# Optimization experiments

Hardware: AMD Instinct MI355X
Metric: run time of the kernel (lower is better)

The kernel has to match this reference:

```python
"""Hybrid parallel-branch decoder layer (Griffin-style gated merge of three token mixers).

Inputs:
  x         (BATCH, SEQ, D_MODEL)  residual stream
  mem       (BATCH, MEM_LEN, D_MODEL) fixed memory tokens
  positions (BATCH, SEQ) int32 absolute positions used by rotary embeddings
  per-layer parameters stacked along a leading DEPTH axis
Output:
  (BATCH, SEQ, D_MODEL)

Per layer: h = RMSNorm(x); one combined input projection of h is partitioned into
  branch A: DSA sparse attention (lightweight ReLU indexer -> top-k key gather) + SiLU gate path
  branch B: multi-head latent attention (low-rank q / kv, decoupled rotary key) + SiLU gate path
  branch M: 4-head cross-attention into the memory tokens + SiLU gate path
  three per-channel sigmoid merge gates (one per branch)
Each branch output * silu(gate path) is projected to D_MODEL, the branches are merged by
their sigmoid gates, and one output projection returns to the residual stream.
"""
import jax, jax.numpy as jnp
from jax import lax
import numpy as np

D_MODEL = 1024
BATCH = 8
SEQ = 2048
DEPTH = 1

MEM_LEN = 256
ROPE_THETA = 500000.0
EPS = 1e-6
NEG = -1e30
Q_BLOCK = 128
N_BRANCH = 3
BRANCH_WIDTH = 512
A_HEADS = 8
A_HEAD_DIM = 64
A_ROT = A_HEAD_DIM // 4
IDX_HEADS = 8
IDX_DIM = 64
TOPK_MAX = 256
B_HEADS = 8
B_NOPE = 64
B_ROPE = 32
B_VDIM = 64
B_QK = B_NOPE + B_ROPE
B_Q_RANK = 384
B_KV_RANK = 256
M_HEADS = 4
M_HEAD_DIM = 128

SPLITS = (
    A_HEADS * A_HEAD_DIM,
    A_HEADS * A_HEAD_DIM,
    A_HEADS * A_HEAD_DIM,
    IDX_HEADS * IDX_DIM,
    IDX_DIM,
    IDX_HEADS,
    BRANCH_WIDTH,
    B_Q_RANK,
    B_KV_RANK,
    B_ROPE,
    BRANCH_WIDTH,
    M_HEADS * M_HEAD_DIM,
    BRANCH_WIDTH,
    N_BRANCH * D_MODEL,
)
D_IN = (4 * A_HEADS * A_HEAD_DIM + IDX_DIM + IDX_HEADS + BRANCH_WIDTH
        + B_Q_RANK + B_KV_RANK + B_ROPE + BRANCH_WIDTH
        + M_HEADS * M_HEAD_DIM + BRANCH_WIDTH + N_BRANCH * D_MODEL)


def rms_norm(x, g):
    xf = x.astype(jnp.float32)
    y = xf * lax.rsqrt(jnp.mean(xf * xf, axis=-1, keepdims=True) + EPS)
    return (y * g.astype(jnp.float32)).astype(x.dtype)


def rope_tables(positions, rot_dim):
    inv_freq = ROPE_THETA ** (-(jnp.arange(0, rot_dim, 2, dtype=jnp.float32) / rot_dim))
    ang = positions.astype(jnp.float32)[..., None] * inv_freq
    return jnp.cos(ang), jnp.sin(ang)


def rotate(x, cos, sin):
    half = x.shape[-1] // 2
    x1 = x[..., :half].astype(jnp.float32)
    x2 = x[..., half:].astype(jnp.float32)
    return jnp.concatenate([x1 * cos - x2 * sin, x2 * cos + x1 * sin], axis=-1).astype(x.dtype)


def partial_rope(x, cos, sin):
    rd = 2 * cos.shape[-1]
    return jnp.concatenate([rotate(x[..., :rd], cos, sin), x[..., rd:]], axis=-1)


def to_blocks(t, nb):
    b = t.shape[0]
    return jnp.moveaxis(t.reshape((b, nb, Q_BLOCK) + t.shape[2:]), 1, 0)


def from_blocks(t):
    t = jnp.moveaxis(t, 0, 1)
    return t.reshape((t.shape[0], t.shape[1] * t.shape[2]) + t.shape[3:])


def dsa_attention(q, k, v, qi, ki, wi):
    """q,k,v (B,S,H,D); qi (B,S,HI,DI); ki (B,S,DI); wi (B,S,HI). Causal top-k sparse attention."""
    b, s, h, d = q.shape
    nb = s // Q_BLOCK
    topk = min(TOPK_MAX, s // 4)
    key_pos = jnp.arange(s)
    ki_f = ki.astype(jnp.float32)
    scale = d ** -0.5

    def one_block(args):
        qb, qib, wib, start = args
        q_pos = start + jnp.arange(Q_BLOCK)
        causal = key_pos[None, :] <= q_pos[:, None]
        dots = jnp.einsum('bqhc,bsc->bhqs', qib.astype(jnp.float32), ki_f) * (IDX_DIM ** -0.5)
        index = jnp.einsum('bhqs,bqh->bqs', jax.nn.relu(dots),
                           wib.astype(jnp.float32) * (IDX_HEADS ** -0.5))
        index = jnp.where(causal[None], index, NEG)
        _, idx = lax.top_k(index, topk)
        valid = idx <= q_pos[None, :, None]
        k_sel = jax.vmap(lambda kb, ib: kb[ib])(k, idx)
        v_sel = jax.vmap(lambda vb, ib: vb[ib])(v, idx)
        sc = jnp.einsum('bqhd,bqkhd->bhqk', qb, k_sel).astype(jnp.float32) * scale
        sc = jnp.where(valid[:, None], sc, NEG)
        p = jax.nn.softmax(sc, axis=-1).astype(v.dtype)
        return jnp.einsum('bhqk,bqkhd->bqhd', p, v_sel)

    starts = jnp.arange(nb) * Q_BLOCK
    out = lax.map(one_block, (to_blocks(q, nb), to_blocks(qi, nb), to_blocks(wi, nb), starts))
    return from_blocks(out)


def causal_attention(q, k, v):
    """Dense causal attention swept over 128-query blocks. q,k (B,S,H,Dq); v (B,S,H,Dv)."""
    b, s, h, dq = q.shape
    nb = s // Q_BLOCK
    key_pos = jnp.arange(s)
    scale = dq ** -0.5

    def one_block(args):
        qb, start = args
        q_pos = start + jnp.arange(Q_BLOCK)
        sc = jnp.einsum('bqhd,bkhd->bhqk', qb, k).astype(jnp.float32) * scale
        sc = jnp.where((key_pos[None, :] <= q_pos[:, None])[None, None], sc, NEG)
        p = jax.nn.softmax(sc, axis=-1).astype(v.dtype)
        return jnp.einsum('bhqk,bkhd->bqhd', p, v)

    starts = jnp.arange(nb) * Q_BLOCK
    return from_blocks(lax.map(one_block, (to_blocks(q, nb), starts)))


def setup_inputs(seed: int = 0) -> dict:
    key = jax.random.key(seed)
    ks = jax.random.split(key, 24)
    f32 = jnp.float32

    def w(k, shape, fan_in):
        return jax.random.normal(k, shape, f32) * (fan_in ** -0.5)

    def gain(k, shape):
        return 1.0 + 0.02 * jax.random.normal(k, shape, f32)

    x = jax.random.normal(ks[0], (BATCH, SEQ, D_MODEL), f32)
    mem = jax.random.normal(ks[1], (BATCH, MEM_LEN, D_MODEL), f32)
    offsets = jax.random.randint(ks[2], (BATCH, 1), 0, 4096, dtype=jnp.int32)
    positions = offsets + jnp.arange(SEQ, dtype=jnp.int32)[None, :]
    return {
        "x": x,
        "mem": mem,
        "positions": positions,
        "g_norm": gain(ks[3], (DEPTH, D_MODEL)),
        "w_in": w(ks[4], (DEPTH, D_MODEL, D_IN), D_MODEL),
        "g_qn_a": gain(ks[5], (DEPTH, A_HEAD_DIM)),
        "g_kn_a": gain(ks[6], (DEPTH, A_HEAD_DIM)),
        "g_cq": gain(ks[7], (DEPTH, B_Q_RANK)),
        "g_ckv": gain(ks[8], (DEPTH, B_KV_RANK)),
        "w_uq": w(ks[9], (DEPTH, B_Q_RANK, B_HEADS * B_QK), B_Q_RANK),
        "w_ukv": w(ks[10], (DEPTH, B_KV_RANK, B_HEADS * (B_NOPE + B_VDIM)), B_KV_RANK),
        "g_qn_b": gain(ks[11], (DEPTH, B_QK)),
        "g_kn_b": gain(ks[12], (DEPTH, B_QK)),
        "g_mem": gain(ks[13], (DEPTH, D_MODEL)),
        "w_mem_kv": w(ks[14], (DEPTH, D_MODEL, 2 * M_HEADS * M_HEAD_DIM), D_MODEL),
        "g_qn_m": gain(ks[15], (DEPTH, M_HEAD_DIM)),
        "g_kn_m": gain(ks[16], (DEPTH, M_HEAD_DIM)),
        "w_branch": w(ks[17], (DEPTH, N_BRANCH, BRANCH_WIDTH, D_MODEL), BRANCH_WIDTH),
        "w_out": w(ks[18], (DEPTH, D_MODEL, D_MODEL), D_MODEL),
    }


def reference(x, mem, positions, g_norm, w_in, g_qn_a, g_kn_a, g_cq, g_ckv, w_uq, w_ukv,
              g_qn_b, g_kn_b, g_mem, w_mem_kv, g_qn_m, g_kn_m, w_branch, w_out):
    b, s, _ = x.shape
    m_len = mem.shape[1]
    cos_a, sin_a = rope_tables(positions, A_ROT)
    cos_b, sin_b = rope_tables(positions, B_ROPE)
    split_at = [int(o) for o in np.cumsum(SPLITS)[:-1]]

    for layer in range(DEPTH):
        h = rms_norm(x, g_norm[layer])
        proj = h @ w_in[layer]
        (q_a, k_a, v_a, q_i, k_i, w_i, z_a, c_q, c_kv, k_rope, z_b, q_m, z_m,
         gate_logits) = jnp.split(proj, split_at, axis=-1)

        q_a = partial_rope(rms_norm(q_a.reshape(b, s, A_HEADS, A_HEAD_DIM), g_qn_a[layer]),
                           cos_a[:, :, None], sin_a[:, :, None])
        k_a = partial_rope(rms_norm(k_a.reshape(b, s, A_HEADS, A_HEAD_DIM), g_kn_a[layer]),
                           cos_a[:, :, None], sin_a[:, :, None])
        v_a = v_a.reshape(b, s, A_HEADS, A_HEAD_DIM)
        q_i = partial_rope(q_i.reshape(b, s, IDX_HEADS, IDX_DIM), cos_a[:, :, None], sin_a[:, :, None])
        k_i = partial_rope(k_i, cos_a, sin_a)
        o_a = dsa_attention(q_a, k_a, v_a, q_i, k_i, w_i)

        q_b = (rms_norm(c_q, g_cq[layer]) @ w_uq[layer]).reshape(b, s, B_HEADS, B_QK)
        kv_b = (rms_norm(c_kv, g_ckv[layer]) @ w_ukv[layer]).reshape(b, s, B_HEADS, B_NOPE + B_VDIM)
        k_nope, v_b = kv_b[..., :B_NOPE], kv_b[..., B_NOPE:]
        k_b = jnp.concatenate(
            [k_nope, jnp.broadcast_to(k_rope[:, :, None, :], (b, s, B_HEADS, B_ROPE))], axis=-1)
        q_b = rms_norm(q_b, g_qn_b[layer])
        k_b = rms_norm(k_b, g_kn_b[layer])
        q_b = jnp.concatenate(
            [q_b[..., :B_NOPE], rotate(q_b[..., B_NOPE:], cos_b[:, :, None], sin_b[:, :, None])], axis=-1)
        k_b = jnp.concatenate(
            [k_b[..., :B_NOPE], rotate(k_b[..., B_NOPE:], cos_b[:, :, None], sin_b[:, :, None])], axis=-1)
        o_b = causal_attention(q_b, k_b, v_b)

        kv_m = (rms_norm(mem, g_mem[layer]) @ w_mem_kv[layer]).reshape(b, m_len, 2, M_HEADS, M_HEAD_DIM)
        k_m = rms_norm(kv_m[:, :, 0], g_kn_m[layer])
        v_m = kv_m[:, :, 1]
        q_m = rms_norm(q_m.reshape(b, s, M_HEADS, M_HEAD_DIM), g_qn_m[layer])
        sc_m = jnp.einsum('bqhd,bmhd->bhqm', q_m, k_m).astype(jnp.float32) * (M_HEAD_DIM ** -0.5)
        p_m = jax.nn.softmax(sc_m, axis=-1).astype(v_m.dtype)
        o_m = jnp.einsum('bhqm,bmhd->bqhd', p_m, v_m)

        ys = jnp.stack([
            o_a.reshape(b, s, BRANCH_WIDTH) * jax.nn.silu(z_a),
            o_b.reshape(b, s, BRANCH_WIDTH) * jax.nn.silu(z_b),
            o_m.reshape(b, s, BRANCH_WIDTH) * jax.nn.silu(z_m),
        ], axis=0)
        branch = jnp.einsum('nbsw,nwd->nbsd', ys, w_branch[layer])
        gates = jax.nn.sigmoid(
            gate_logits.reshape(b, s, N_BRANCH, D_MODEL).astype(jnp.float32)).astype(x.dtype)
        merged = jnp.einsum('bsnd,nbsd->bsd', gates, branch)
        x = x + merged @ w_out[layer]
    return x
```

## Files before the change

kernel.hip:

```cpp
#include <hip/hip_runtime.h>
#include <cstdio>
#include <cstdint>
namespace pg8 {
#define PG8_LAS __attribute__((address_space(3)))
typedef unsigned short bf16_t;
typedef short bf16x8 __attribute__((ext_vector_type(8)));
typedef float f32x4 __attribute__((ext_vector_type(4)));
typedef unsigned u32x4 __attribute__((ext_vector_type(4)));
constexpr int BM = 256, BK = 64, HALF = 128, HTB = HALF * BK * 2  , STAGE_BYTES = 8 * HTB, NXCD = 8, WGM = 8;

__host__ __device__ __forceinline__ int lds_byte(int r, int c) { const int st = (r >> 4) * 2 + (c >> 5), rr = r & 15, cc = c & 31, ob = rr * 64 + cc * 2; return st * 1024 + (ob ^ (((ob >> 9) & 1) << 5)); }
__host__ __device__ __forceinline__ void stage_rc(int b, int& R, int& C) { const int st = b / 1024, sb = b % 1024, swz = sb ^ (((sb >> 9) & 1) << 5); R = (st >> 1) * 16 + swz / 64; C = (st & 1) * 32 + (swz % 64) / 2; }
__host__ __device__ __forceinline__ int perm32(int rho) { const int n = rho >> 4, i = rho & 15; return 8 * (i >> 2) + 4 * n + (i & 3); }

struct Unit { int pm, pn; };
struct Gemm { const bf16_t* A; const bf16_t* Bt; int M, N, K, lda; };

struct StaticOrder {
    int nM, nN, nwg, G, c;
    __host__ __device__ void init(int M, int N, int G_, int c_) { nM = M / BM; nN = N / BM; nwg = nM * nN; G = G_; c = c_; }
    __host__ __device__ bool next(int i, Unit& u) const {
        const long L = (long)i * G + c; if (L >= nwg) return false;
        int wgid = (int)L; { const int q = nwg / NXCD, r = nwg % NXCD, xcd = wgid % NXCD, off = wgid / NXCD; wgid = (xcd < r ? xcd * (q + 1) : r * (q + 1) + (xcd - r) * q) + off; }
        const int nig = WGM * nN, gid = wgid / nig, fm = gid * WGM, gsz = (nM - fm) < WGM ? (nM - fm) : WGM;
// ... 600 lines not shown
        const float m_new = __builtin_fmaxf(m_run, mx);
        const float alpha = __builtin_amdgcn_exp2f(m_run - m_new);
        m_run = m_new;
        float ls = 0.f;
#pragma unroll
        for (int i = 0; i < 16; ++i) { s0[i] = __builtin_amdgcn_exp2f(s0[i] - m_new); s1[i] = __builtin_amdgcn_exp2f(s1[i] - m_new); ls += s0[i] + s1[i]; }
        l_run = l_run * alpha + ls;
#pragma unroll
        for (int mt = 0; mt < NMT; ++mt)
#pragma unroll
            for (int i = 0; i < 16; ++i) o[mt][i] *= alpha;
        v4u pf[2][2];
#pragma unroll
        for (int s = 0; s < 2; ++s) {
            pf[0][s] = (v4u){pk2(s0[8 * s], s0[8 * s + 1]), pk2(s0[8 * s + 2], s0[8 * s + 3]), pk2(s0[8 * s + 4], s0[8 * s + 5]), pk2(s0[8 * s + 6], s0[8 * s + 7])};
            pf[1][s] = (v4u){pk2(s1[8 * s], s1[8 * s + 1]), pk2(s1[8 * s + 2], s1[8 * s + 3]), pk2(s1[8 * s + 4], s1[8 * s + 5]), pk2(s1[8 * s + 6], s1[8 * s + 7])};
        }
#pragma unroll
        for (int mt = 0; mt < NMT; ++mt)
#pragma unroll
            for (int p = 0; p < 2; ++p)
#pragma unroll
                for (int s = 0; s < 2; ++s) {
                    const LAS bf16* vp = Vc + (32 * mt + r) * VP + 32 * p + 16 * s + 4 * hh;
                    const s16x4 lo = *(const LAS s16x4*)(vp), hi = *(const LAS s16x4*)(vp + 8);
                    const bf16x8 a = (bf16x8){lo[0], lo[1], lo[2], lo[3], hi[0], hi[1], hi[2], hi[3]};
                    o[mt] = __builtin_amdgcn_mfma_f32_32x32x16_bf16(a, __builtin_bit_cast(bf16x8, pf[p][s]), o[mt], 0, 0, 0);
                }
        }
    }
#undef ATT_PREFETCH
    const float l_tot = half_sum(l_run);
    const float inv = 1.0f / l_tot;
    const size_t row = (size_t)(qlo + r);
#pragma unroll
    for (int mt = 0; mt < NMT; ++mt)
#pragma unroll
        for (int g4 = 0; g4 < 4; ++g4) {
            const int d = 32 * mt + 8 * g4 + 4 * hh;
            float ov[4];
#pragma unroll
            for (int i = 0; i < 4; ++i) ov[i] = o[mt][4 * g4 + i] * inv;
            if (Zb) { const v2u zw = *(const v2u*)(Zb + row * PP + d); const float z[4] = {bflo(zw.x), bfhi(zw.x), bflo(zw.y), bfhi(zw.y)};
#pragma unroll
                for (int i = 0; i < 4; ++i) ov[i] *= z[i] * __builtin_amdgcn_rcpf(1.0f + __expf(-z[i])); }
            v2u ow; ow.x = pk2(ov[0], ov[1]); ow.y = pk2(ov[2], ov[3]);
            *(v2u*)(Ob + row * PP + d) = ow;
        }
}

template <int DQK, int MODE>
__device__ __forceinline__ void attn_unit_pipe(LAS unsigned char* lds, const bf16* Qb, int qpitch, const bf16* Kb, int kpitch, const bf16* VTb, int skv,
                                               const unsigned* maskb, bf16* Ob, int q0) {
    constexpr int DV = 64, KP = DQK + 8, VP = 72, BUFE = 64 * KP + DV * VP;
    constexpr int CPR = DQK / 8, NCK = 64 * CPR, NCV = DV * 8, RK = (NCK + 511) / 512, RV = (NCV + 511) / 512, NKS = DQK / 16, NMT = DV / 32;
    static_assert(NCV == 512 && (NCK == 512 || NCK == 768), "staging map");
    int tid_ = threadIdx.x; asm volatile("" : "+v"(tid_));
    const int tid = tid_, lane = tid & 63, w = __builtin_amdgcn_readfirstlane(tid >> 6), r = lane & 31, hh = lane >> 5;
    const int NT = (q0 + 256) / 64;
    const int qlo = q0 + 32 * w;
    const int NTw = ((qlo + 31) >> 6) + 1;
    int krow[RK], kcc[RK];
#pragma unroll
    for (int i = 0; i < RK; ++i) { int c = tid + 512 * i; if (c >= NCK) c -= 256; krow[i] = c / CPR; kcc[i] = c % CPR; }
    const int vd = tid >> 3, vcc = tid & 7;
    bf16x8 qf[NKS];
    { const bf16* qrow = Qb + (size_t)(qlo + r) * qpitch + 8 * hh;
#pragma unroll
      for (int ks = 0; ks < NKS; ++ks) qf[ks] = *(const bf16x8*)(qrow + 16 * ks); }
    f32x16 o[NMT];
#pragma unroll
    for (int mt = 0; mt < NMT; ++mt)
#pragma unroll
        for (int i = 0; i < 16; ++i) o[mt][i] = 0.f;
    float m_run = NEGF, l_run = 0.f, alpha = 1.f;
    v4u kreg[2][RK], vreg[2][RV]; v2u mset[2];
    const unsigned* mrowp = MODE == 2 ? maskb + (size_t)(qlo + r) * 64 : nullptr;
#define PL_LOAD(S_, tile_) do { const int tl_ = (tile_) < NT ? (tile_) : NT - 1; \
        if (MODE == 2) { const int mt_ = (tile_) >= 2 ? ((tile_) - 2 < 32 ? (tile_) - 2 : 31) : 0; mset[S_] = *(const v2u*)(mrowp + 2 * mt_); }     \
        _Pragma("unroll") for (int i_ = 0; i_ < RK; ++i_) kreg[S_][i_] = *(const v4u*)(Kb + (size_t)(64 * tl_ + krow[i_]) * kpitch + 8 * kcc[i_]); \
        vreg[S_][0] = *(const v4u*)(VTb + (size_t)vd * skv + 64 * tl_ + 8 * vcc); } while (0)
#define PL_STAGE(S_, buf_) do { LAS bf16* Kd_ = (LAS bf16*)lds + (buf_) * BUFE; LAS bf16* Vd_ = Kd_ + 64 * KP; \
        _Pragma("unroll") for (int i_ = 0; i_ < RK; ++i_) *(LAS v4u*)(Kd_ + krow[i_] * KP + 8 * kcc[i_]) = kreg[S_][i_]; \
        *(LAS v4u*)(Vd_ + vd * VP + 8 * vcc) = vreg[S_][0]; } while (0)
#define PL_QK(t_, D0_, D1_) do { const LAS bf16* Kc_ = (const LAS bf16*)lds + ((t_) & 3) * BUFE; \
        _Pragma("unroll") for (int i_ = 0; i_ < 16; ++i_) { D0_[i_] = 0.f; D1_[i_] = 0.f; } \
        _Pragma("unroll") for (int ks_ = 0; ks_ < NKS; ++ks_) { \
            const bf16x8 a0_ = *(const LAS bf16x8*)(Kc_ + r * KP + 16 * ks_ + 8 * hh); const bf16x8 a1_ = *(const LAS bf16x8*)(Kc_ + (32 + r) * KP + 16 * ks_ + 8 * hh); \
            D0_ = __builtin_amdgcn_mfma_f32_32x32x16_bf16(a0_, qf[ks_], D0_, 0, 0, 0); D1_ = __builtin_amdgcn_mfma_f32_32x32x16_bf16(a1_, qf[ks_], D1_, 0, 0, 0); } } while (0)
#define PL_PV(t_) do { const LAS bf16* Vc_ = (const LAS bf16*)lds + ((t_) & 3) * BUFE + 64 * KP; \
        _Pragma("unroll") for (int mt_ = 0; mt_ < NMT; ++mt_) _Pragma("unroll") for (int i_ = 0; i_ < 16; ++i_) o[mt_][i_] *= alpha; \
        _Pragma("unroll") for (int mt_ = 0; mt_ < NMT; ++mt_) _Pragma("unroll") for (int p_ = 0; p_ < 2; ++p_) _Pragma("unroll") for (int s_ = 0; s_ < 2; ++s_) { \
            const LAS bf16* vp_ = Vc_ + (32 * mt_ + r) * VP + 32 * p_ + 16 * s_ + 4 * hh; \
            const s16x4 lo_ = *(const LAS s16x4*)(vp_), hi_ = *(const LAS s16x4*)(vp_ + 8); \
            const bf16x8 a_ = (bf16x8){lo_[0], lo_[1], lo_[2], lo_[3], hi_[0], hi_[1], hi_[2], hi_[3]}; \
            o[mt_] = __builtin_amdgcn_mfma_f32_32x32x16_bf16(a_, __builtin_bit_cast(bf16x8, pf[p_][s_]), o[mt_], 0, 0, 0); } } while (0)
#define PL_SOFTMAX(t_, C0_, C1_, MK_, CAUSAL_) do { \
        if (MODE == 2) { const unsigned w0_ = (MK_).x >> (4 * hh), w1_ = (MK_).y >> (4 * hh); \
            _Pragma("unroll") for (int i_ = 0; i_ < 16; ++i_) { const int bit_ = (i_ & 3) + 8 * (i_ >> 2); if (!((w0_ >> bit_) & 1u)) C0_[i_] = NEGF; if (!((w1_ >> bit_) & 1u)) C1_[i_] = NEGF; } } \
        if (CAUSAL_) { const int qg_ = qlo + r; \
            _Pragma("unroll") for (int i_ = 0; i_ < 16; ++i_) { const int key_ = 64 * (t_) + crow(i_, hh); if (key_ > qg_) C0_[i_] = NEGF; if (key_ + 32 > qg_) C1_[i_] = NEGF; } } \
        float mx_ = C0_[0]; \
        _Pragma("unroll") for (int i_ = 1; i_ < 16; ++i_) mx_ = __builtin_fmaxf(mx_, C0_[i_]); \
        _Pragma("unroll") for (int i_ = 0; i_ < 16; ++i_) mx_ = __builtin_fmaxf(mx_, C1_[i_]); \
        mx_ = half_max(mx_); \
        const float mn_ = __builtin_fmaxf(m_run, mx_); alpha = __builtin_amdgcn_exp2f(m_run - mn_); m_run = mn_; \
        float ls_ = 0.f; \
        _Pragma("unroll") for (int i_ = 0; i_ < 16; ++i_) { C0_[i_] = __builtin_amdgcn_exp2f(C0_[i_] - mn_); C1_[i_] = __builtin_amdgcn_exp2f(C1_[i_] - mn_); ls_ += C0_[i_] + C1_[i_]; } \
        l_run = l_run * alpha + ls_; \
        _Pragma("unroll") for (int s_ = 0; s_ < 2; ++s_) { \
            pf[0][s_] = (v4u){pk2(C0_[8 * s_], C0_[8 * s_ + 1]), pk2(C0_[8 * s_ + 2], C0_[8 * s_ + 3]), pk2(C0_[8 * s_ + 4], C0_[8 * s_ + 5]), pk2(C0_[8 * s_ + 6], C0_[8 * s_ + 7])}; \
            pf[1][s_] = (v4u){pk2(C1_[8 * s_], C1_[8 * s_ + 1]), pk2(C1_[8 * s_ + 2], C1_[8 * s_ + 3]), pk2(C1_[8 * s_ + 4], C1_[8 * s_ + 5]), pk2(C1_[8 * s_ + 6], C1_[8 * s_ + 7])}; } } while (0)
#define PL_IO(t_, S_) do { PL_STAGE(S_, ((t_) + 2) & 3); PL_LOAD(S_, (t_) + 4); } while (0)
#define PL_STEADY(t_, S_) do { const v2u mk_ = mset[S_]; PL_IO(t_, S_); if (MODE == 2) { asm volatile("" :: "v"(mk_.x), "v"(mk_.y)); } \
        PL_QK((t_) + 1, n0, n1); PL_PV((t_) - 1); PL_SOFTMAX(t_, c0, c1, mk_, false); c0 = n0; c1 = n1; __syncthreads(); } while (0)
#define PL_TAIL(t_, S_) do { const v2u mk_ = mset[S_]; PL_IO(t_, S_); if ((t_) >= 1) PL_PV((t_) - 1); PL_SOFTMAX(t_, c0, c1, mk_, MODE == 1); PL_PV(t_); __syncthreads(); } while (0)
    f32x16 c0, c1, n0, n1; v4u pf[2][2];
    PL_LOAD(0, 0); PL_LOAD(1, 1);
    PL_STAGE(0, 0); PL_STAGE(1, 1);
    PL_LOAD(0, 2); PL_LOAD(1, 3);
    __syncthreads();
    PL_QK(0, c0, c1);
    int t = 0;
    if (NTw >= 2) {
        { const v2u mk_ = mset[0]; PL_IO(0, 0); PL_QK(1, n0, n1); PL_SOFTMAX(0, c0, c1, mk_, false); c0 = n0; c1 = n1; __syncthreads(); }
        for (t = 1; t + 1 < NTw; ) {
            PL_STEADY(t, 1); ++t;
            if (t + 1 < NTw) { PL_STEADY(t, 0); ++t; }
        }
    }
    if (t & 1) PL_TAIL(t, 1); else PL_TAIL(t, 0);
    for (++t; t < NT; ++t) { if (t & 1) PL_IO(t, 1); else PL_IO(t, 0); __syncthreads(); }
#undef PL_LOAD
#undef PL_STAGE
#undef PL_QK
#undef PL_PV
#undef PL_SOFTMAX
#undef PL_IO
#undef PL_STEADY
#undef PL_TAIL
    const float l_tot = half_sum(l_run);
    const float inv = 1.0f / l_tot;
    const size_t row = (size_t)(qlo + r);
#pragma unroll
    for (int mt = 0; mt < NMT; ++mt)
#pragma unroll
        for (int g4 = 0; g4 < 4; ++g4) {
            const int d = 32 * mt + 8 * g4 + 4 * hh;
            v2u ow; ow.x = pk2(o[mt][4 * g4] * inv, o[mt][4 * g4 + 1] * inv); ow.y = pk2(o[mt][4 * g4 + 2] * inv, o[mt][4 * g4 + 3] * inv);
            *(v2u*)(Ob + row * PP + d) = ow;
        }
}

__device__ __forceinline__ bf16* gate_row(bf16* G0, bf16* G1, size_t row) { return row < 8192 ? G0 + row * 3072 : G1 + (row - 8192) * 3072; }
struct EpiZG {
    static constexpr bool PERM = true, AFTER_DRAIN = false;
    bf16* P; bf16* G0; bf16* G1;
    __device__ __forceinline__ void operator()(const pg8::f32x4 (&acc)[2][2][4][2], const pg8::Unit& u, int wr, int wc, int fr, int fq) const {
        const int row0 = u.pm * 256 + wr * 64 + fr, cl = wc * 32 + 8 * fq;
        const bool isz = u.pn < 4;
        const int ycol = (u.pn < 2 ? C_YA : C_YB) + (u.pn & 1) * 256, gcol = (u.pn - 4) * 256;
#pragma unroll
        for (int ai = 0; ai < 2; ++ai)
#pragma unroll
            for (int m = 0; m < 4; ++m) { const size_t row = (size_t)(row0 + ai * 128 + m * 16);
#pragma unroll
                for (int bj = 0; bj < 2; ++bj) {
                    const pg8::f32x4 v0 = acc[ai][bj][m][0], v1 = acc[ai][bj][m][1];
                    float rr[8] = {v0[0], v0[1], v0[2], v0[3], v1[0], v1[1], v1[2], v1[3]};
                    if (isz) { bf16* dst = P + row * PP + ycol + cl + bj * 128; const v4u old = *(const v4u*)dst; float yv[8]; UNPACK8(old, yv);
#pragma unroll
                        for (int e = 0; e < 8; ++e) rr[e] = yv[e] * (rr[e] * __builtin_amdgcn_rcpf(1.0f + __expf(-rr[e])));
                        *(v4u*)dst = PACK8(rr); }
                    else { bf16* dst = gate_row(G0, G1, row) + gcol + cl + bj * 128;
#pragma unroll
                        for (int e = 0; e < 8; ++e) rr[e] = __builtin_amdgcn_rcpf(1.0f + __expf(-rr[e]));
                        *(v4u*)dst = PACK8(rr); } } }
    }
};
struct EpiMerge {
    static constexpr bool PERM = true, AFTER_DRAIN = false;
    bf16* Mg; bf16* G0; bf16* G1; int nbr;
    __device__ __forceinline__ void operator()(const pg8::f32x4 (&acc)[2][2][4][2], const pg8::Unit& u, int wr, int wc, int fr, int fq) const {
        const int row0 = u.pm * 256 + wr * 64 + fr, col0 = u.pn * 256 + wc * 32 + 8 * fq;
#pragma unroll
        for (int ai = 0; ai < 2; ++ai)
#pragma unroll
            for (int m = 0; m < 4; ++m) { const size_t row = (size_t)(row0 + ai * 128 + m * 16);
#pragma unroll
                for (int bj = 0; bj < 2; ++bj) { const int col = col0 + bj * 128;
                    const v4u gwd = *(const v4u*)(gate_row(G0, G1, row) + nbr * 1024 + col);
                    float gl[8]; UNPACK8(gwd, gl);
                    const pg8::f32x4 v0 = acc[ai][bj][m][0], v1 = acc[ai][bj][m][1];
                    float rr[8] = {v0[0], v0[1], v0[2], v0[3], v1[0], v1[1], v1[2], v1[3]};
#pragma unroll
                    for (int e = 0; e < 8; ++e) rr[e] *= gl[e];
                    bf16* dst = Mg + row * 1024 + col;
                    if (nbr > 0) { const v4u old = *(const v4u*)dst; float ol[8]; UNPACK8(old, ol);
#pragma unroll
                        for (int e = 0; e < 8; ++e) rr[e] += ol[e]; }
                    *(v4u*)dst = PACK8(rr); } }
    }
};
struct EpiOut {
    static constexpr bool PERM = true, AFTER_DRAIN = false;
    const float* X; float* Out;
    __device__ __forceinline__ void operator()(const pg8::f32x4 (&acc)[2][2][4][2], const pg8::Unit& u, int wr, int wc, int fr, int fq) const {
        const int row0 = u.pm * 256 + wr * 64 + fr, col0 = u.pn * 256 + wc * 32 + 8 * fq;
#pragma unroll
        for (int ai = 0; ai < 2; ++ai)
#pragma unroll
            for (int m = 0; m < 4; ++m) { const size_t row = (size_t)(row0 + ai * 128 + m * 16);
#pragma unroll
                for (int bj = 0; bj < 2; ++bj) { const size_t p = row * 1024 + col0 + bj * 128;
                    const f32x4 x0 = *(const f32x4*)(X + p), x1 = *(const f32x4*)(X + p + 4);
                    const pg8::f32x4 a0 = acc[ai][bj][m][0], a1 = acc[ai][bj][m][1];
                    *(f32x4*)(Out + p) = (f32x4){x0[0] + a0[0], x0[1] + a0[1], x0[2] + a0[2], x0[3] + a0[3]};
                    *(f32x4*)(Out + p + 4) = (f32x4){x1[0] + a1[0], x1[1] + a1[1], x1[2] + a1[2], x1[3] + a1[3]}; } }
    }
};

#define XB_TMO      128
#define XB_XCNT(j)  (256  + 64 * (j))
#define XB_XSUB(j)  (1280 + 64 * (j))
#define XB_XGEN(j)  (2304 + 64 * (j))
#define XB_TOP      3328
#define XB_TOPGEN   3392
#define XCD_BAR_WORDS 3456
#define XB_SPIN_CAP (1u << 18)

__device__ __forceinline__ unsigned xb_ld(unsigned* p)              { return __hip_atomic_load(p, __ATOMIC_RELAXED, __HIP_MEMORY_SCOPE_AGENT); }
__device__ __forceinline__ unsigned xb_add(unsigned* p, unsigned v) { return __hip_atomic_fetch_add(p, v, __ATOMIC_RELAXED, __HIP_MEMORY_SCOPE_AGENT); }
__device__ __forceinline__ unsigned xb_xcc_id() { return (unsigned)__builtin_amdgcn_s_getreg((3 << 11) | 20) & 0xFu; }
#define XB_SPIN(cond, bar) do { unsigned _sp = 0; while (cond) { __builtin_amdgcn_s_sleep(1); \
    if ((++_sp & 255u) == 0u) { if (xb_ld(&(bar)[XB_TMO])) break; if (_sp > XB_SPIN_CAP) { atomicAdd(&(bar)[XB_TMO], 1u); break; } } } } while (0)

struct XcdBarrier {
    unsigned* bar; unsigned x;
    volatile LAS unsigned* st;
};

__device__ __forceinline__ XcdBarrier xcd_barrier_post(unsigned* bar, volatile LAS unsigned* st) {
    XcdBarrier b; b.bar = bar; b.x = xb_xcc_id(); b.st = st;
    if (threadIdx.x == 0) (void)xb_add(&bar[XB_XCNT(b.x)], 1u);
    return b;
}
__device__ __forceinline__ void xcd_barrier_complete(unsigned* bar, unsigned x, unsigned& nloc, unsigned& nx) {
    const unsigned G = gridDim.x * gridDim.y * gridDim.z;
    unsigned sum, cnt, mine, sp = 0u;
    for (;;) {
        sum = 0u; cnt = 0u; mine = 0u;
#pragma unroll
        for (unsigned j = 0; j < 16; ++j) { const unsigned c = xb_ld(&bar[XB_XCNT(j)]); sum += c; cnt += (c > 0u) ? 1u : 0u; mine = (j == x) ? c : mine; }
        if (sum == G) break;
        __builtin_amdgcn_s_sleep(1);
        if ((++sp & 255u) == 0u) { if (xb_ld(&bar[XB_TMO])) break; if (sp > XB_SPIN_CAP) { atomicAdd(&bar[XB_TMO], 1u); break; } }
    }
    nloc = mine > 0u ? mine : 1u; nx = cnt > 0u ? cnt : 1u;
}

__device__ __forceinline__ void xcd_barrier(const XcdBarrier& b) {
    asm volatile("s_waitcnt vmcnt(0)" ::: "memory");
    __syncthreads();
    if (threadIdx.x == 0) {
        unsigned* bar = b.bar;
        __builtin_amdgcn_s_waitcnt(0);
        unsigned nloc = b.st[0], nx = b.st[1];
        if (nloc == 0u) { xcd_barrier_complete(bar, b.x, nloc, nx); b.st[0] = nloc; b.st[1] = nx; }
        const unsigned old = xb_add(&bar[XB_XSUB(b.x)], 1u);
        const unsigned gen = old / nloc;
        if (old + 1u == (gen + 1u) * nloc) {
            __builtin_amdgcn_fence(__ATOMIC_RELEASE, "agent");
            asm volatile("s_waitcnt vmcnt(0)" ::: "memory");
            const unsigned og = xb_add(&bar[XB_TOP], 1u);
            const unsigned tg = og / nx;
            if (og + 1u == (tg + 1u) * nx) xb_add(&bar[XB_TOPGEN], 1u);
            else XB_SPIN(xb_ld(&bar[XB_TOPGEN]) == tg, bar);
            __builtin_amdgcn_fence(__ATOMIC_ACQUIRE, "agent");
            xb_add(&bar[XB_XGEN(b.x)], 1u);
            asm volatile("s_waitcnt vmcnt(0)" ::: "memory");
        } else {
            XB_SPIN(xb_ld(&bar[XB_XGEN(b.x)]) == gen, bar);
            __builtin_amdgcn_fence(__ATOMIC_ACQUIRE, "agent");
            asm volatile("s_waitcnt vmcnt(0)" ::: "memory");
        }
    }
    __syncthreads();
}

template <int DQK, int DV, int MODE>
__device__ __forceinline__ void att_call(bool strip, LAS unsigned char* lds, const bf16* Qb, int qpitch, const bf16* Kb, int kpitch, const bf16* VTb, int skv, const unsigned* maskb, const bf16* Zb, bf16* Ob, int q0) {
    if (ATT_STRIP != 0 && strip) attn_unit<DQK, DV, MODE, ATT_STRIP>(lds, Qb, qpitch, Kb, kpitch, VTb, skv, maskb, Zb, Ob, q0);
    else attn_unit<DQK, DV, MODE, 0>(lds, Qb, qpitch, Kb, kpitch, VTb, skv, maskb, Zb, Ob, q0);
}
struct Args { const float* in[19]; const int* pos; float* out; unsigned char* ws; };
typedef const __attribute__((address_space(4))) Args* kargs_t;
#define PHASE_BEGIN \
    kargs_t ap_ = (kargs_t)__builtin_amdgcn_kernarg_segment_ptr(); asm volatile("" : "+s"(ap_)); \
    int tid = threadIdx.x; asm volatile("" : "+v"(tid)); \
    const int lane = tid & 63, wave = __builtin_amdgcn_readfirstlane(tid >> 6), G = gridDim.x, NGW = G * 8, gw = blockIdx.x * 8 + wave; \
    unsigned char* const ws = ap_->ws; unsigned char* const dob = (unsigned char*)ap_->out; const int* const pos = ap_->pos; float* const outp = ap_->out; unsigned* const ctl = (unsigned*)(ws + WS_CTL); \
    const float* const x = ap_->in[0]; const float* const mem = ap_->in[1]; \
    const float* const g_norm = ap_->in[3]; const float* const w_in = ap_->in[4]; const float* const g_qn_a = ap_->in[5]; const float* const g_kn_a = ap_->in[6]; \
    const float* const g_cq = ap_->in[7]; const float* const g_ckv = ap_->in[8]; const float* const w_uq = ap_->in[9]; const float* const w_ukv = ap_->in[10]; \
    const float* const g_qn_b = ap_->in[11]; const float* const g_kn_b = ap_->in[12]; const float* const g_mem = ap_->in[13]; const float* const w_mem_kv = ap_->in[14]; \
    const float* const g_qn_m = ap_->in[15]; const float* const g_kn_m = ap_->in[16]; const float* const w_branch = ap_->in[17]; const float* const w_out = ap_->in[18]; \
    bf16* const WinT = (bf16*)(ws + WS_WIN); bf16* const WuqT = (bf16*)(ws + WS_WUQ); bf16* const WukvT = (bf16*)(ws + WS_WUKV); bf16* const WmemT = (bf16*)(ws + WS_WMEM); \
    bf16* const WbrT = (bf16*)(ws + WS_WBR); bf16* const WoutT = (bf16*)(ws + WS_WOUT); \
    float* const ropeA = (float*)(ws + WS_ROPEA); float* const ropeB = (float*)(ws + WS_ROPEB); \
    bf16* const MN = (bf16*)(ws + WS_MN); bf16* const KVM = (bf16*)(ws + WS_KVM); bf16* const VTM = (bf16*)(ws + WS_VTM); \
    float* const WI = (float*)(ws + WS_WI); unsigned* const MASK = (unsigned*)(ws + WS_MASK); \
    bf16* const VTA = (bf16*)(dob + DO_VTA); bf16* const VTB = (bf16*)(dob + DO_VTB); bf16* const KB = (bf16*)(dob + DO_KB); \
    bf16* const Hh = (bf16*)(ws + WS_H); bf16* const MG = (bf16*)(ws + WS_H); bf16* const QB = (bf16*)(ws + WS_QB); \
    bf16* const KVB = (bf16*)(ws + WS_KVB); bf16* const GT0 = (bf16*)(dob + DO_G0); bf16* const GT1 = (bf16*)(ws + WS_G1); bf16* const P = (bf16*)(ws + WS_P); \
    (void)lane; (void)NGW; (void)gw; (void)ctl; \
    (void)pos; (void)outp; (void)x; (void)mem; (void)g_norm; (void)w_in; (void)g_qn_a; (void)g_kn_a; (void)g_cq; (void)g_ckv; (void)w_uq; (void)w_ukv; (void)g_qn_b; (void)g_kn_b; (void)g_mem; (void)w_mem_kv; \
    (void)g_qn_m; (void)g_kn_m; (void)w_branch; (void)w_out; (void)WinT; (void)WuqT; (void)WukvT; (void)WmemT; (void)WbrT; (void)WoutT; (void)ropeA; (void)ropeB; (void)MN; (void)KVM; (void)VTM; (void)WI; (void)MASK; \
    (void)VTA; (void)VTB; (void)Hh; (void)KB; (void)QB; (void)KVB; (void)MG; (void)GT0; (void)GT1; (void)P
#define GRID_BARRIER() do { kargs_t bp_ = (kargs_t)__builtin_amdgcn_kernarg_segment_ptr(); asm volatile("" : "+s"(bp_)); \
    XcdBarrier b_; b_.bar = (unsigned*)(bp_->ws + WS_CTL) + 4096; b_.x = xb_xcc_id(); b_.st = (volatile LAS unsigned*)(lds + LDS_BYTES - 32); xcd_barrier(b_); } while (0)

__global__ void __launch_bounds__(512, 2) fwd_kernel(Args a) {
    extern __shared__ __attribute__((aligned(16))) unsigned char lds_raw[];
    LAS unsigned char* const lds = (LAS unsigned char*)lds_raw;
    volatile LAS int* const slot = (volatile LAS int*)(lds + LDS_SLOT);
    if (threadIdx.x < 16) ((LAS unsigned*)(lds + LDS_BYTES - 64))[threadIdx.x] = 0u;
    __syncthreads();
    (void)xcd_barrier_post((unsigned*)(a.ws + WS_CTL) + 4096, (volatile LAS unsigned*)(lds + LDS_BYTES - 32));

    for (int rep = 0; rep < REP_P0; ++rep) { PHASE_BEGIN;
        LAS float* scr = (LAS float*)(lds + wave * 16384);
        constexpr int I_IN = 16 * (NP / 32), I_UQ = 6 * 24, I_UKV = 4 * 32, I_MEM = 16 * 32, I_BR = 8 * 32, I_OUT = 16 * 32;
        constexpr int NITEMS = I_IN + I_UQ + I_UKV + I_MEM + 3 * I_BR + I_OUT;
        for (int it = gw; it < NITEMS; it += NGW) {
            int r = it;
            if (r < I_IN) { transpose_item<true>(w_in, 1024, DIN, NP, WinT, scr, r, lane); continue; } r -= I_IN;
            if (r < I_UQ) { transpose_item<false>(w_uq, 384, 768, 768, WuqT, scr, r, lane); continue; } r -= I_UQ;
            if (r < I_UKV) { transpose_item<false>(w_ukv, 256, 1024, 1024, WukvT, scr, r, lane); continue; } r -= I_UKV;
            if (r < I_MEM) { transpose_item<false>(w_mem_kv, 1024, 1024, 1024, WmemT, scr, r, lane); continue; } r -= I_MEM;
            if (r < 3 * I_BR) { const int nb = r / I_BR; transpose_item<false>(w_branch + (size_t)nb * 512 * 1024, 512, 1024, 1024, WbrT + (size_t)nb * 1024 * 512, scr, r % I_BR, lane); continue; } r -= 3 * I_BR;
            transpose_item<false>(w_out, 1024, 1024, 1024, WoutT, scr, r, lane);
        }
        for (int idx = blockIdx.x * 512 + tid; idx < TT * 24; idx += G * 512) {
            const int t = idx / 24, i = idx % 24; const float pf = (float)pos[t];
            if (i < 8) { const float ang = pf * INVA[i]; ropeA[t * 16 + i] = cosf(ang); ropeA[t * 16 + 8 + i] = sinf(ang); }
            else { const int j = i - 8; const float ang = pf * INVB[j]; ropeB[t * 32 + j] = cosf(ang); ropeB[t * 32 + 16 + j] = sinf(ang); }
        }
        for (int m = gw; m < NB * MEML; m += NGW) rms_row_1024(mem + (size_t)m * DM, g_mem, MN + (size_t)m * DM, lane);
        for (int rp = 0; rp < REP_PH; ++rp)
        for (int m = gw; m < TT; m += NGW) rms_row_1024(x + (size_t)m * DM, g_norm, Hh + (size_t)m * DM, lane);
    }
    GRID_BARRIER();
    for (int es = 0; es < EXTRA_SYNCS; ++es) GRID_BARRIER();

    for (int rep = 0; rep < REP_G1; ++rep) { PHASE_BEGIN;
        pg8::Gemm g{Hh, WinT, TT, PP, 1024, 1024}; pg8::StaticOrder S; S.init(TT, PP, G, (int)blockIdx.x);
        pg8::EpiBf16<0> E{P, PP, nullptr, 0, 0, 1.f};
        pg8::gemm_phase<pg8::EpiBf16<0>, pg8::StaticOrder, true, true>(lds, g, S, E);
    }
    { PHASE_BEGIN;
        pg8::Gemm g{MN, WmemT, NB * MEML, 1024, 1024, 1024}; pg8::StaticOrder S; S.init(NB * MEML, 1024, G, (int)((blockIdx.x + 64) % G));
        pg8::EpiBf16<0> E{KVM, 1024, nullptr, 0, 0, 1.f};
        pg8::gemm_phase<pg8::EpiBf16<0>, pg8::StaticOrder, true, true>(lds, g, S, E);
    }
    GRID_BARRIER();
    { PHASE_BEGIN;
        float ga[8], gk[8], gq[8], gc[8], gm[8];
#pragma unroll
        for (int j = 0; j < 8; ++j) { ga[j] = g_qn_a[8 * (lane & 7) + j]; gk[j] = g_kn_a[8 * (lane & 7) + j]; gm[j] = g_qn_m[8 * (lane & 15) + j]; gq[j] = lane < 48 ? g_cq[8 * lane + j] : 0.f; gc[j] = lane < 32 ? g_ckv[8 * lane + j] : 0.f; }
        for (int dp = 0; dp < DUMMY_POST1; ++dp)
            for (int m = gw; m < TT; m += NGW)
                post1_row(P + (size_t)m * PP, QB + (size_t)(m & 1023) * 4096, ropeA + (size_t)m * 16, ga, gk, gq, gc, gm, (float*)KVB + (size_t)m * 8, lane);
        for (int m = gw; m < TT; m += NGW)
            post1_row(P + (size_t)m * PP, P + (size_t)m * PP, ropeA + (size_t)m * 16, ga, gk, gq, gc, gm, WI + (size_t)m * 8, lane);
        for (int rt = 0; rt < REP_TR; ++rt)
        transpose_v(P, PP, C_VA, 64, 8, 64, SEQ, NB, VTA, gw, NGW, lane);
        for (int m = gw; m < NB * MEML; m += NGW) km_row(KVM + (size_t)m * 1024, g_kn_m, lane);
        for (int rt = 0; rt < REP_TR; ++rt)
        transpose_v(KVM, 1024, 512, 128, 4, 128, MEML, NB, VTM, gw, NGW, lane);
    }
    GRID_BARRIER();
    for (int rep = 0; rep < REP_G2; ++rep) { PHASE_BEGIN;
        pg8::Gemm g{P + C_CQ, WuqT, TT, 768, 384, PP}; pg8::StaticOrder S; S.init(TT, 768, G, (int)blockIdx.x);
        pg8::EpiBf16<0> E{QB, 768, nullptr, 0, 0, 1.f};
        pg8::gemm_phase<pg8::EpiBf16<0>, pg8::StaticOrder, true, true>(lds, g, S, E);
    }
    for (int rep = 0; rep < REP_G2; ++rep) { PHASE_BEGIN;
        pg8::Gemm g{P + C_CKV, WukvT, TT, 1024, 256, PP}; pg8::StaticOrder S; S.init(TT, 1024, G, (int)((blockIdx.x + 192) % G));
        pg8::EpiBf16<0> E{KVB, 1024, nullptr, 0, 0, 1.f};
        pg8::gemm_phase<pg8::EpiBf16<0>, pg8::StaticOrder, true, true>(lds, g, S, E);
    }
    for (int rep = 0; rep < REP_IDX; ++rep) { if (rep > 0) GRID_BARRIER();
        PHASE_BEGIN;
        unsigned* const q_idx = ctl + 64 * (0 + 4 * rep);
        for (;;) {
            const int u = next_unit(q_idx, slot);
            if (u >= NB * 128) break;
            const int tb = 127 - (u >> 3), bb = u & 7;
            indexer_unit((LAS float*)lds, P, WI, MASK, bb, tb);
        }
    }
    GRID_BARRIER();
    { PHASE_BEGIN;
        LAS float* scr = (LAS float*)(lds + wave * 8192);
        float gqv[12], gkv[12];
#pragma unroll
        for (int e = 0; e < 12; ++e) { gqv[e] = g_qn_b[12 * (lane & 7) + e]; gkv[e] = g_kn_b[12 * (lane & 7) + e]; }
        for (int dp = 0; dp < DUMMY_POST2; ++dp)
            for (int m = gw; m < TT; m += NGW)
                post2_row(QB + (size_t)m * 768, (bf16*)MASK + (size_t)(m & 1023) * 768, KVB + (size_t)m * 1024, P + (size_t)m * PP, (bf16*)MASK + (size_t)(1024 + (m & 1023)) * 768, ropeB + (size_t)m * 32, gqv, gkv, scr, lane);
        for (int m = gw; m < TT; m += NGW)
            post2_row(QB + (size_t)m * 768, QB + (size_t)m * 768, KVB + (size_t)m * 1024, P + (size_t)m * PP, KB + (size_t)m * 768, ropeB + (size_t)m * 32, gqv, gkv, scr, lane);
        for (int rt = 0; rt < REP_TR; ++rt)
        transpose_v(KVB, 1024, 64, 128, 8, 64, SEQ, NB, VTB, gw, NGW, lane);
    }
    GRID_BARRIER();
    for (int rep = 0; rep < REP_ATT; ++rep) { if (rep > 0) GRID_BARRIER();
        PHASE_BEGIN;
        unsigned* const q_att = ctl + 64 * (1 + 4 * rep);
        for (;;) {
            const int u = next_unit(q_att, slot);
            if (u >= 1280) break;
            if (u < 1024) {
                const int qb = 7 - (u >> 7), wi = u & 127, bh = wi & 63, bb = bh >> 3, h = bh & 7;
                const size_t r0 = (size_t)bb * SEQ;
                if (wi < 64) attn_unit_pipe<96, 1>(lds, QB + r0 * 768 + h * 96, 768, KB + r0 * 768 + h * 96, 768, VTB + (size_t)((bb * 8 + h) * 64) * SEQ, SEQ, nullptr,
                                                   P + r0 * PP + C_YB + h * 64, qb * 256);
                else attn_unit_pipe<64, 2>(lds, P + r0 * PP + C_QA + h * 64, PP, P + r0 * PP + C_KA + h * 64, PP, VTA + (size_t)((bb * 8 + h) * 64) * SEQ, SEQ, MASK + r0 * 64,
                                           P + r0 * PP + C_YA + h * 64, qb * 256);
            } else {
                const int v = u - 1024, qb = v & 7, bh = v >> 3, bb = bh >> 2, h = bh & 3;
                const size_t r0 = (size_t)bb * SEQ;
                att_call<128, 128, 0>(rep == 0 && REP_ATT > 1, lds, P + r0 * PP + C_QM + h * 128, PP, KVM + (size_t)bb * MEML * 1024 + h * 128, 1024, VTM + (size_t)((bb * 4 + h) * 128) * MEML, MEML, nullptr,
                                       P + r0 * PP + C_ZM + h * 128, P + r0 * PP + C_YM + h * 128, qb * 256);
            }
        }
    }
    GRID_BARRIER();
    for (int rep = 0; rep < 1; ++rep) { PHASE_BEGIN;
        pg8::Gemm g{Hh, WinT + (size_t)PP * 1024, TT, NZG, 1024, 1024}; pg8::StaticOrder S; S.init(TT, NZG, G, (int)blockIdx.x);
        EpiZG E{P, GT0, GT1};
        pg8::gemm_phase<EpiZG, pg8::StaticOrder, true, true>(lds, g, S, E);
    }
    GRID_BARRIER();
    for (int nbr = 0; nbr < 3 * REP_G4; ++nbr) { const int nb = nbr % 3; PHASE_BEGIN;
        pg8::Gemm g{P + (nb == 0 ? C_YA : (nb == 1 ? C_YB : C_YM)), WbrT + (size_t)nb * 1024 * 512, TT, 1024, 512, PP}; pg8::StaticOrder S; S.init(TT, 1024, G, (int)blockIdx.x);
        EpiMerge E{MG, GT0, GT1, nb};
        pg8::gemm_phase<EpiMerge, pg8::StaticOrder, true, true>(lds, g, S, E);
    }
    GRID_BARRIER();
    for (int rep = 0; rep < REP_G5; ++rep) { PHASE_BEGIN;
        pg8::Gemm g{MG, WoutT, TT, 1024, 1024, 1024}; pg8::StaticOrder S; S.init(TT, 1024, G, (int)blockIdx.x);
        EpiOut E{x, outp};
        pg8::gemm_phase<EpiOut, pg8::StaticOrder, true, true>(lds, g, S, E);
    }
}

extern "C" void kernel_launch(void* const* d_in, const int* in_sizes, int n_in, void* d_out, int out_size, void* d_ws, size_t ws_size, hipStream_t stream) {
    static int grid = 0;
    if (grid == 0) {
        if (n_in != 19 || out_size != TT * DM || ws_size < WS_END) { fprintf(stderr, "kernel_launch: unexpected problem (n_in %d, out %d, ws %zu); nothing launched\n", n_in, out_size, ws_size); grid = -1; return; }
        int dev = 0, cus = 0, per_cu = 0;
        if (hipGetDevice(&dev) != hipSuccess || hipDeviceGetAttribute(&cus, hipDeviceAttributeMultiprocessorCount, dev) != hipSuccess) { grid = -1; return; }
        if (hipFuncSetAttribute((const void*)fwd_kernel, hipFuncAttributeMaxDynamicSharedMemorySize, LDS_BYTES) != hipSuccess) { fprintf(stderr, "kernel_launch: hipFuncSetAttribute failed\n"); grid = -1; return; }
        if (hipOccupancyMaxActiveBlocksPerMultiprocessor(&per_cu, (const void*)fwd_kernel, 512, LDS_BYTES) != hipSuccess || per_cu < 1) { fprintf(stderr, "kernel_launch: occupancy query reports %d blocks per CU\n", per_cu); (void)hipGetLastError(); grid = -1; return; }
        grid = cus;
    }
    if (grid < 0) return;
    (void)hipMemsetAsync((char*)d_ws + WS_CTL, 0, 65536, stream);
    Args a{};
    for (int i = 0; i < 19; ++i) a.in[i] = (const float*)d_in[i];
    a.pos = (const int*)d_in[2]; a.out = (float*)d_out; a.ws = (unsigned char*)d_ws;
    hipLaunchKernelGGL(fwd_kernel, dim3(grid), dim3(512), LDS_BYTES, stream, a);
    const hipError_t e = hipPeekAtLastError();
    if (e != hipSuccess) fprintf(stderr, "kernel_launch: launch failed: %s (grid %d)\n", hipGetErrorString(e), grid);
}
```

Before: 835.1 us.

## Add dedicated memory cross-attention unit and rebalance attention work queue order

```diff
diff --git a/kernel.hip b/kernel.hip
--- a/kernel.hip
+++ b/kernel.hip
@@ -776,6 +776,95 @@
         }
 }
 
+__device__ __forceinline__ void attn_unit_mem(LAS unsigned char* lds, const bf16* Qb, const bf16* Kb, const bf16* VTb, const bf16* Zb, bf16* Ob, int q0) {
+    constexpr int DQK = 128, KP = DQK + 8, VP = MEML + 8, NKS = DQK / 16, NMT = 4;
+    LAS bf16* Ks = (LAS bf16*)lds; LAS bf16* Vs = Ks + MEML * KP;
+    int tid_ = threadIdx.x; asm volatile("" : "+v"(tid_));
+    const int tid = tid_, lane = tid & 63, w = __builtin_amdgcn_readfirstlane(tid >> 6), r = lane & 31, hh = lane >> 5;
+    { v4u kk[8], vv[8];
+#pragma unroll
+      for (int i = 0; i < 8; ++i) { const int c = tid + 512 * i; kk[i] = *(const v4u*)(Kb + (size_t)(c >> 4) * 1024 + 8 * (c & 15)); vv[i] = *(const v4u*)(VTb + (size_t)(c >> 5) * MEML + 8 * (c & 31)); }
+#pragma unroll
+      for (int i = 0; i < 8; ++i) { const int c = tid + 512 * i; *(LAS v4u*)(Ks + (c >> 4) * KP + 8 * (c & 15)) = kk[i]; *(LAS v4u*)(Vs + (c >> 5) * VP + 8 * (c & 31)) = vv[i]; } }
+    __syncthreads();
+#pragma unroll 1
+    for (int qb = 0; qb < 2; ++qb) {
+        const int qlo = q0 + 256 * qb + 32 * w;
+        bf16x8 qf[NKS];
+        { const bf16* qrow = Qb + (size_t)(qlo + r) * PP + 8 * hh;
+#pragma unroll
+          for (int ks = 0; ks < NKS; ++ks) qf[ks] = *(const bf16x8*)(qrow + 16 * ks); }
+        f32x16 o[NMT];
+#pragma unroll
+        for (int mt = 0; mt < NMT; ++mt)
+#pragma unroll
+            for (int i = 0; i < 16; ++i) o[mt][i] = 0.f;
+        float m_run = NEGF, l_run = 0.f;
+#pragma unroll 1
+        for (int sub = 0; sub < MEML / 64; ++sub) {
+            const LAS bf16* Kc = Ks + 64 * sub * KP; const LAS bf16* Vc = Vs + 64 * sub;
+            f32x16 s0, s1;
+#pragma unroll
+            for (int i = 0; i < 16; ++i) { s0[i] = 0.f; s1[i] = 0.f; }
+#pragma unroll
+            for (int ks = 0; ks < NKS; ++ks) {
+                const bf16x8 a0 = *(const LAS bf16x8*)(Kc + r * KP + 16 * ks + 8 * hh);
+                const bf16x8 a1 = *(const LAS bf16x8*)(Kc + (32 + r) * KP + 16 * ks + 8 * hh);
+                s0 = __builtin_amdgcn_mfma_f32_32x32x16_bf16(a0, qf[ks], s0, 0, 0, 0);
+                s1 = __builtin_amdgcn_mfma_f32_32x32x16_bf16(a1, qf[ks], s1, 0, 0, 0);
+            }
+            float mx = s0[0];
+#pragma unroll
+            for (int i = 1; i < 16; ++i) mx = __builtin_fmaxf(mx, s0[i]);
+#pragma unroll
+            for (int i = 0; i < 16; ++i) mx = __builtin_fmaxf(mx, s1[i]);
+            mx = half_max(mx);
+            const float m_new = __builtin_fmaxf(m_run, mx);
+            const float alpha = __builtin_amdgcn_exp2f(m_run - m_new);
+            m_run = m_new;
+            float ls = 0.f;
+#pragma unroll
+            for (int i = 0; i < 16; ++i) { s0[i] = __builtin_amdgcn_exp2f(s0[i] - m_new); s1[i] = __builtin_amdgcn_exp2f(s1[i] - m_new); ls += s0[i] + s1[i]; }
+            l_run = l_run * alpha + ls;
+#pragma unroll
+            for (int mt = 0; mt < NMT; ++mt)
+#pragma unroll
+                for (int i = 0; i < 16; ++i) o[mt][i] *= alpha;
+            v4u pf[2][2];
+#pragma unroll
+            for (int s = 0; s < 2; ++s) {
+                pf[0][s] = (v4u){pk2(s0[8 * s], s0[8 * s + 1]), pk2(s0[8 * s + 2], s0[8 * s + 3]), pk2(s0[8 * s + 4], s0[8 * s + 5]), pk2(s0[8 * s + 6], s0[8 * s + 7])};
+                pf[1][s] = (v4u){pk2(s1[8 * s], s1[8 * s + 1]), pk2(s1[8 * s + 2], s1[8 * s + 3]), pk2(s1[8 * s + 4], s1[8 * s + 5]), pk2(s1[8 * s + 6], s1[8 * s + 7])};
+            }
+#pragma unroll
+            for (int mt = 0; mt < NMT; ++mt)
+#pragma unroll
+                for (int p = 0; p < 2; ++p)
+#pragma unroll
+                    for (int s = 0; s < 2; ++s) {
+                        const LAS bf16* vp = Vc + (32 * mt + r) * VP + 32 * p + 16 * s + 4 * hh;
+                        const s16x4 lo = *(const LAS s16x4*)(vp), hi = *(const LAS s16x4*)(vp + 8);
+                        const bf16x8 a = (bf16x8){lo[0], lo[1], lo[2], lo[3], hi[0], hi[1], hi[2], hi[3]};
+                        o[mt] = __builtin_amdgcn_mfma_f32_32x32x16_bf16(a, __builtin_bit_cast(bf16x8, pf[p][s]), o[mt], 0, 0, 0);
+                    }
+        }
+        const float inv = 1.0f / half_sum(l_run);
+        const size_t row = (size_t)(qlo + r);
+#pragma unroll
+        for (int mt = 0; mt < NMT; ++mt)
+#pragma unroll
+            for (int g4 = 0; g4 < 4; ++g4) {
+                const int d = 32 * mt + 8 * g4 + 4 * hh;
+                const v2u zw = *(const v2u*)(Zb + row * PP + d); const float z[4] = {bflo(zw.x), bfhi(zw.x), bflo(zw.y), bfhi(zw.y)};
+                float ov[4];
+#pragma unroll
+                for (int i = 0; i < 4; ++i) ov[i] = o[mt][4 * g4 + i] * inv * (z[i] * __builtin_amdgcn_rcpf(1.0f + __expf(-z[i])));
+                v2u ow; ow.x = pk2(ov[0], ov[1]); ow.y = pk2(ov[2], ov[3]);
+                *(v2u*)(Ob + row * PP + d) = ow;
+            }
+    }
+}
+
 __device__ __forceinline__ bf16* gate_row(bf16* G0, bf16* G1, size_t row) { return row < 8192 ? G0 + row * 3072 : G1 + (row - 8192) * 3072; }
 struct EpiZG {
     static constexpr bool PERM = true, AFTER_DRAIN = false;
@@ -1044,19 +1133,20 @@
         unsigned* const q_att = ctl + 64 * (1 + 4 * rep);
         for (;;) {
             const int u = next_unit(q_att, slot);
-            if (u >= 1280) break;
-            if (u < 1024) {
-                const int qb = 7 - (u >> 7), wi = u & 127, bh = wi & 63, bb = bh >> 3, h = bh & 7;
+            if (u >= 1152) break;
+            if (u < 704 || u >= 832) {
+                const int uu = u < 704 ? u : u - 128, cls = uu >> 6, bh = uu & 63, bb = bh >> 3, h = bh & 7;
+                const bool isA = (0x52a7u >> cls) & 1u; const int qb = (int)((0x11232435467567ull >> (4 * cls)) & 15ull);
                 const size_t r0 = (size_t)bb * SEQ;
-                if (wi < 64) attn_unit_pipe<96, 1>(lds, QB + r0 * 768 + h * 96, 768, KB + r0 * 768 + h * 96, 768, VTB + (size_t)((bb * 8 + h) * 64) * SEQ, SEQ, nullptr,
+                if (!isA) attn_unit_pipe<96, 1>(lds, QB + r0 * 768 + h * 96, 768, KB + r0 * 768 + h * 96, 768, VTB + (size_t)((bb * 8 + h) * 64) * SEQ, SEQ, nullptr,
                                                    P + r0 * PP + C_YB + h * 64, qb * 256);
                 else attn_unit_pipe<64, 2>(lds, P + r0 * PP + C_QA + h * 64, PP, P + r0 * PP + C_KA + h * 64, PP, VTA + (size_t)((bb * 8 + h) * 64) * SEQ, SEQ, MASK + r0 * 64,
                                            P + r0 * PP + C_YA + h * 64, qb * 256);
             } else {
-                const int v = u - 1024, qb = v & 7, bh = v >> 3, bb = bh >> 2, h = bh & 3;
+                const int v = u - 704, hq = v & 3, bh = v >> 2, bb = bh >> 2, h = bh & 3;
                 const size_t r0 = (size_t)bb * SEQ;
-                att_call<128, 128, 0>(rep == 0 && REP_ATT > 1, lds, P + r0 * PP + C_QM + h * 128, PP, KVM + (size_t)bb * MEML * 1024 + h * 128, 1024, VTM + (size_t)((bb * 4 + h) * 128) * MEML, MEML, nullptr,
-                                       P + r0 * PP + C_ZM + h * 128, P + r0 * PP + C_YM + h * 128, qb * 256);
+                attn_unit_mem(lds, P + r0 * PP + C_QM + h * 128, KVM + (size_t)bb * MEML * 1024 + h * 128, VTM + (size_t)((bb * 4 + h) * 128) * MEML,
+                              P + r0 * PP + C_ZM + h * 128, P + r0 * PP + C_YM + h * 128, hq * 512);
             }
         }
     }
```

Result: no change. 834.2 us (-0.1%).
